# Kernel tuning notes

Hardware: AMD Instinct MI355X
Metric: run time of the kernel (lower is better)

Reference implementation:

```python
import jax
import jax.numpy as jnp
from jax import lax

D_MODEL = 1024
BATCH = 16
SEQ = 256
DEPTH = 4
DEC_BATCH = 4
DEC_SEQ = 1024
PAST_LEN = 256

GRID_W = 64
N_MIXERS = 3
N_MLA_LAYERS = (DEPTH + 2) // 3
N_GMLP_LAYERS = (DEPTH + 1) // 3
N_SWA_LAYERS = DEPTH // 3
ALPHA = (2.0 * DEPTH) ** 0.25
BETA = (8.0 * DEPTH) ** -0.25
MLA_HEADS = 8
MLA_Q_LORA = 384
MLA_KV_LORA = 256
MLA_NOPE = 128
MLA_ROPE = 64
MLA_V = 128
GM_FF = 6 * D_MODEL
GM_HALF = GM_FF // 2
GM_GROUPS = 8
CHUNK = 128
SWA_HEADS = 16
SWA_KV_HEADS = 4
SWA_HEAD_DIM = 64
WINDOW = 128
BAND = 128
N_EXPERTS = 16
EXPERT_FF = 2 * D_MODEL
EC_CAPACITY = 2
Q_BLOCK = 128
ROPE_BASE = 10000.0
NEG_INF = -1e30
EPS = 1e-6
F32 = jnp.float32


def rms_norm(x, gain):
    x32 = x.astype(F32)
    y = x32 * lax.rsqrt(jnp.mean(x32 * x32, axis=-1, keepdims=True) + EPS)
    return y.astype(x.dtype) * gain


def layer_norm(x, gain, bias=None):
    x32 = x.astype(F32)
    mu = jnp.mean(x32, axis=-1, keepdims=True)
    var = jnp.mean(jnp.square(x32 - mu), axis=-1, keepdims=True)
    y = ((x32 - mu) * lax.rsqrt(var + EPS)).astype(x.dtype) * gain
    return y if bias is None else y + bias


def modulation(cond, w, b):
    m = jax.nn.silu(cond) @ w + b
    return jnp.split(m[:, None, :], 6, axis=-1)


def axial_rope(x):
    L, d = x.shape[1], x.shape[-1]
    rows = L // GRID_W
    t_row = jnp.repeat(jnp.arange(rows), GRID_W).astype(F32)
    t_col = jnp.tile(jnp.arange(GRID_W), rows).astype(F32)
    n_freq = d // 4
    inv_freq = ROPE_BASE ** (-jnp.arange(n_freq, dtype=F32) / n_freq)

    def rot(xa, t):
        ang = t[:, None] * inv_freq[None, :]
        cos = jnp.cos(ang)[None, :, None, :]
        sin = jnp.sin(ang)[None, :, None, :]
        x1, x2 = jnp.split(xa, 2, axis=-1)
        return jnp.concatenate([x1 * cos - x2 * sin, x2 * cos + x1 * sin], axis=-1)

    xr, xc = jnp.split(x.astype(F32), 2, axis=-1)
    return jnp.concatenate([rot(xr, t_row), rot(xc, t_col)], axis=-1).astype(x.dtype)


def dense_attn(q, k, v, scale, sink=None):
    B, Lq, Hk, G, dk = q.shape
    nq = Lq // Q_BLOCK
    qb = jnp.moveaxis(q.reshape(B, nq, Q_BLOCK, Hk, G, dk), 1, 0)

    def one_block(qi):
        s = jnp.einsum('bqhgd,bkhd->bhgqk', qi, k).astype(F32) * scale
        if sink is not None:
            sk = jnp.broadcast_to(sink.astype(F32)[None, :, :, None, None], s.shape[:-1] + (1,))
            p = jax.nn.softmax(jnp.concatenate([s, sk], axis=-1), axis=-1)[..., :-1]
        else:
            p = jax.nn.softmax(s, axis=-1)
        return jnp.einsum('bhgqk,bkhd->bqhgd', p.astype(v.dtype), v)

    o = lax.map(one_block, qb)
    return jnp.moveaxis(o, 0, 1).reshape(B, Lq, Hk * G * v.shape[-1])


def window_attn(q, k, v, k_ctx, v_ctx, sink, scale):
    B, L, Hk, G, d = q.shape
    Lc = k_ctx.shape[1]
    nb = L // BAND
    qb = q.reshape(B, nb, BAND, Hk, G, d)

    def band(t):
        tp = jnp.pad(t, ((0, 0), (BAND, BAND), (0, 0), (0, 0))).reshape(B, nb + 2, BAND, Hk, t.shape[-1])
        return jnp.concatenate([tp[:, :-2], tp[:, 1:-1], tp[:, 2:]], axis=2)

    kb, vb = band(k), band(v)
    qi = jnp.arange(BAND)[:, None]
    kj = jnp.arange(3 * BAND)[None, :]
    rel = kj - BAND - qi
    kpos = jnp.arange(nb)[:, None, None] * BAND + kj[None] - BAND
    valid = (jnp.abs(rel) <= WINDOW)[None] & (kpos >= 0) & (kpos < L)

    s_loc = jnp.einsum('bnqhgd,bnkhd->bnhgqk', qb, kb).astype(F32) * scale
    s_loc = jnp.where(valid[None, :, None, None], s_loc, NEG_INF)
    s_ctx = jnp.einsum('bnqhgd,bchd->bnhgqc', qb, k_ctx).astype(F32) * scale
    s_sink = jnp.broadcast_to(sink.astype(F32)[None, None, :, :, None, None], s_loc.shape[:-1] + (1,))
    p = jax.nn.softmax(jnp.concatenate([s_loc, s_ctx, s_sink], axis=-1), axis=-1)
    p_loc = p[..., :3 * BAND].astype(v.dtype)
    p_ctx = p[..., 3 * BAND:3 * BAND + Lc].astype(v.dtype)
    o = (jnp.einsum('bnhgqk,bnkhd->bnqhgd', p_loc, vb)
         + jnp.einsum('bnhgqc,bchd->bnqhgd', p_ctx, v_ctx))
    return o.reshape(B, L, Hk * G * d)


def mla_project(h, w_in, q_gain, kv_gain, w_q_up):
    z = h @ w_in
    c_q, c_kv, k_pe = jnp.split(z, [MLA_Q_LORA, MLA_Q_LORA + MLA_KV_LORA], axis=-1)
    q = jnp.einsum('blr,rhd->blhd', rms_norm(c_q, q_gain), w_q_up)
    return q, rms_norm(c_kv, kv_gain), k_pe


def mla_keys_values(c_kv, k_pe, w_kv_up):
    kv = jnp.einsum('blr,rhd->blhd', c_kv, w_kv_up)
    k_nope, v = jnp.split(kv, [MLA_NOPE], axis=-1)
    k_rope = jnp.broadcast_to(k_pe[:, :, None, :], k_nope.shape[:3] + (MLA_ROPE,))
    return jnp.concatenate([k_nope, k_rope], axis=-1), v


def mla_context(h, w_in, q_gain, kv_gain, w_q_up, w_kv_up, w_out):
    q, c_kv, k_pe = mla_project(h, w_in, q_gain, kv_gain, w_q_up)
    k, v = mla_keys_values(c_kv, k_pe, w_kv_up)
    o = dense_attn(q[:, :, :, None, :], k, v, (MLA_NOPE + MLA_ROPE) ** -0.5)
    return o @ w_out, c_kv, k_pe


def mla_latent(h, ckv_ctx, kpe_ctx, w_in, q_gain, kv_gain, w_q_up, w_kv_up, w_out):
    q, c_kv, k_pe = mla_project(h, w_in, q_gain, kv_gain, w_q_up)
    q = jnp.concatenate([q[..., :MLA_NOPE], axial_rope(q[..., MLA_NOPE:])], axis=-1)
    k_pe = axial_rope(k_pe[:, :, None, :])[:, :, 0, :]
    k_lat, v_lat = mla_keys_values(c_kv, k_pe, w_kv_up)
    k_ctx, v_ctx = mla_keys_values(ckv_ctx, kpe_ctx, w_kv_up)
    k = jnp.concatenate([k_ctx, k_lat], axis=1)
    v = jnp.concatenate([v_ctx, v_lat], axis=1)
    o = dense_attn(q[:, :, :, None, :], k, v, (MLA_NOPE + MLA_ROPE) ** -0.5)
    return o @ w_out


def gmlp(h, w_in, v_gain, w_s, b_s, w_out):
    B, L, _ = h.shape
    z = jax.nn.gelu(h @ w_in)
    u, v = jnp.split(z, 2, axis=-1)
    v = layer_norm(v, v_gain)
    nc = L // CHUNK
    v = v.reshape(B, nc, CHUNK, GM_GROUPS, GM_HALF // GM_GROUPS)
    mixed = jnp.einsum('gnm,bkmgc->bkngc', w_s, v) + b_s.T[None, None, :, :, None]
    return (u * mixed.reshape(B, L, GM_HALF)) @ w_out


def swa_project(h, w_qkv):
    B, L, _ = h.shape
    qkv = h @ w_qkv
    q, k, v = jnp.split(qkv, [SWA_HEADS * SWA_HEAD_DIM, (SWA_HEADS + SWA_KV_HEADS) * SWA_HEAD_DIM], axis=-1)
    return (q.reshape(B, L, SWA_HEADS, SWA_HEAD_DIM),
            k.reshape(B, L, SWA_KV_HEADS, SWA_HEAD_DIM),
            v.reshape(B, L, SWA_KV_HEADS, SWA_HEAD_DIM))


def swa_context(h, w_qkv, sink, w_out):
    B, L, _ = h.shape
    q, k, v = swa_project(h, w_qkv)
    G = SWA_HEADS // SWA_KV_HEADS
    o = dense_attn(q.reshape(B, L, SWA_KV_HEADS, G, SWA_HEAD_DIM), k, v,
                   SWA_HEAD_DIM ** -0.5, sink.reshape(SWA_KV_HEADS, G))
    return o @ w_out, k, v


def swa_latent(h, k_ctx, v_ctx, w_qkv, sink, w_out):
    B, L, _ = h.shape
    q, k, v = swa_project(h, w_qkv)
    q, k = axial_rope(q), axial_rope(k)
    G = SWA_HEADS // SWA_KV_HEADS
    o = window_attn(q.reshape(B, L, SWA_KV_HEADS, G, SWA_HEAD_DIM), k, v, k_ctx, v_ctx,
                    sink.reshape(SWA_KV_HEADS, G), SWA_HEAD_DIM ** -0.5)
    return o @ w_out


def ec_moe(h, router, w_gate, w_up, w_down):
    x = h.reshape(-1, h.shape[-1])
    n_tok = x.shape[0]
    cap = EC_CAPACITY * n_tok // N_EXPERTS
    aff = jax.nn.softmax((x @ router).astype(F32), axis=-1)
    gate, idx = lax.top_k(aff.T, cap)
    xe = x[idx]
    hid = jax.nn.silu(jnp.einsum('ecd,edf->ecf', xe, w_gate)) * jnp.einsum('ecd,edf->ecf', xe, w_up)
    ye = jnp.einsum('ecf,efd->ecd', hid, w_down) * gate[..., None].astype(x.dtype)
    out = jnp.zeros_like(x).at[idx.reshape(-1)].add(ye.reshape(-1, x.shape[-1]))
    return out.reshape(h.shape)


def setup_inputs(seed: int = 0) -> dict:
    key = jax.random.key(seed)
    keys = jax.random.split(key, 40)
    counter = iter(range(40))

    def nrm(shape, scale=1.0):
        return jax.random.normal(keys[next(counter)], shape, F32) * scale

    d = D_MODEL
    return {
        'x_prompt': nrm((BATCH, SEQ, d)),
        'x_sample': nrm((DEC_BATCH, DEC_SEQ, d)),
        'cache_mla_ckv': nrm((DEC_BATCH, N_MLA_LAYERS, PAST_LEN, MLA_KV_LORA)),
        'cache_mla_kpe': nrm((DEC_BATCH, N_MLA_LAYERS, PAST_LEN, MLA_ROPE)),
        'cache_swa_k': nrm((DEC_BATCH, N_SWA_LAYERS, PAST_LEN, SWA_KV_HEADS, SWA_HEAD_DIM)),
        'cache_swa_v': nrm((DEC_BATCH, N_SWA_LAYERS, PAST_LEN, SWA_KV_HEADS, SWA_HEAD_DIM)),
        'c': nrm((DEC_BATCH, d)),
        'c_ctx': nrm((d,)),
        'mod_w': nrm((DEPTH, d, 6 * d), 0.5 * d ** -0.5),
        'mod_b': nrm((DEPTH, 6 * d), 0.02),
        'ln_gain': 1.0 + nrm((DEPTH, 2, d), 0.02),
        'ln_bias': nrm((DEPTH, 2, d), 0.02),
        'mla_w_in': nrm((N_MLA_LAYERS, d, MLA_Q_LORA + MLA_KV_LORA + MLA_ROPE), d ** -0.5),
        'mla_q_gain': 1.0 + nrm((N_MLA_LAYERS, MLA_Q_LORA), 0.02),
        'mla_kv_gain': 1.0 + nrm((N_MLA_LAYERS, MLA_KV_LORA), 0.02),
        'mla_w_q_up': nrm((N_MLA_LAYERS, MLA_Q_LORA, MLA_HEADS, MLA_NOPE + MLA_ROPE), MLA_Q_LORA ** -0.5),
        'mla_w_kv_up': nrm((N_MLA_LAYERS, MLA_KV_LORA, MLA_HEADS, MLA_NOPE + MLA_V), MLA_KV_LORA ** -0.5),
        'mla_w_out': nrm((N_MLA_LAYERS, MLA_HEADS * MLA_V, d), BETA * (MLA_HEADS * MLA_V) ** -0.5),
        'gm_w_in': nrm((N_GMLP_LAYERS, d, GM_FF), d ** -0.5),
        'gm_v_gain': 1.0 + nrm((N_GMLP_LAYERS, GM_HALF), 0.02),
        'gm_w_s': nrm((N_GMLP_LAYERS, GM_GROUPS, CHUNK, CHUNK), 0.5 * CHUNK ** -0.5),
        'gm_b_s': 1.0 + nrm((N_GMLP_LAYERS, GM_GROUPS, CHUNK), 0.1),
        'gm_w_out': nrm((N_GMLP_LAYERS, GM_HALF, d), BETA * GM_HALF ** -0.5),
        'swa_w_qkv': nrm((N_SWA_LAYERS, d, (SWA_HEADS + 2 * SWA_KV_HEADS) * SWA_HEAD_DIM), d ** -0.5),
        'swa_sink': nrm((N_SWA_LAYERS, SWA_HEADS), 0.5),
# ... rest of the reference not shown
```

## Files before the change

### kernel.hip

```cpp
#include <hip/hip_runtime.h>
#include <stdint.h>
#include <stdio.h>

#ifndef N_LAUNCH_PER_PHASE
#define N_LAUNCH_PER_PHASE 0
#endif

#define DEVI __device__ __forceinline__
#define LAS __attribute__((address_space(3)))
typedef unsigned short bf16_t;
typedef short bf16x8 __attribute__((ext_vector_type(8)));
typedef float f32x4 __attribute__((ext_vector_type(4)));
typedef float f32x2 __attribute__((ext_vector_type(2)));
typedef unsigned u32x4 __attribute__((ext_vector_type(4)));
typedef int i32x4 __attribute__((ext_vector_type(4)));
typedef unsigned u32x2 __attribute__((ext_vector_type(2)));
typedef LAS unsigned char lds_t;

constexpr int D = 1024;
constexpr int NTOK = 8192, NPR = 4096;
constexpr int NROWS_KV = 9216;
constexpr int DEPTH = 4;
constexpr float ALPHA_F = 1.681792830507429f;
constexpr float EPS_F = 1e-6f;
// ... 124 lines not shown
            const unsigned og = xb_add(&bar[XB_TOP], 1u);
            const unsigned tg = og / nx;
            if (og + 1u == (tg + 1u) * nx) xb_add(&bar[XB_TOPGEN], 1u);
            else XB_SPIN(xb_ld(&bar[XB_TOPGEN]) == tg, bar);
            __builtin_amdgcn_fence(__ATOMIC_ACQUIRE, "agent");
            xb_add(&bar[XB_XGEN(b.x)], 1u);
            asm volatile("s_waitcnt vmcnt(0)" ::: "memory");
        } else {
            XB_SPIN(xb_ld(&bar[XB_XGEN(b.x)]) == gen, bar);
            __builtin_amdgcn_fence(__ATOMIC_ACQUIRE, "agent");
            asm volatile("s_waitcnt vmcnt(0)" ::: "memory");
        }
    }
    __syncthreads();
}

typedef __bf16 bf16x2_t __attribute__((ext_vector_type(2)));
DEVI unsigned pk_bf16(float lo, float hi) {
    f32x2 f = {lo, hi}; bf16x2_t v = __builtin_convertvector(f, bf16x2_t); unsigned r; __builtin_memcpy(&r, &v, 4); return r; }
DEVI float bf_lo(unsigned w) { return __uint_as_float(w << 16); }
DEVI float bf_hi(unsigned w) { return __uint_as_float(w & 0xffff0000u); }
DEVI bf16x8 lds_ld128(lds_t* p) { return *(LAS bf16x8*)p; }
DEVI void lds_st128(lds_t* p, u32x4 v) { *(LAS u32x4*)p = v; }
DEVI int lane_id_fresh() { unsigned z = 0u; asm volatile("" : "+s"(z)); return (int)__builtin_amdgcn_mbcnt_hi(~0u, __builtin_amdgcn_mbcnt_lo(~0u, z)); }
DEVI float wave_sum(float v) {
#pragma unroll
    for (int o = 32; o >= 1; o >>= 1) v += __shfl_xor(v, o);
    return v;
}
DEVI float fexp2(float x) { return __builtin_amdgcn_exp2f(x); }
DEVI float frcp(float x) { return __builtin_amdgcn_rcpf(x); }
DEVI float silu_f(float x) { return x * frcp(1.0f + fexp2(-LOG2E * x)); }
DEVI float gelu_tanh_f(float x) {
    const float y = 0.7978845608028654f * (x + 0.044715f * x * x * x);
    const float e = fexp2((2.0f * LOG2E) * y);
    const float t = 1.0f - 2.0f * frcp(e + 1.0f);
    return 0.5f * x * (1.0f + t);
}
DEVI int cond_of_row(int row) { return row < NPR ? 0 : 1 + ((row - NPR) >> 10); }

struct Params {
    const float *x_prompt, *x_sample, *cache_ckv, *cache_kpe, *cache_k, *cache_v, *c, *c_ctx, *mod_w, *mod_b, *ln_gain, *ln_bias,
        *mla_w_in, *mla_q_gain, *mla_kv_gain, *mla_w_q_up, *mla_w_kv_up, *mla_w_out,
        *gm_w_in, *gm_v_gain, *gm_w_s, *gm_b_s, *gm_w_out, *swa_w_qkv, *swa_sink, *swa_w_out,
        *moe_router, *moe_w_gate, *moe_w_up, *moe_w_down;
    float* out;
    unsigned* bar;
    float *mod, *X0, *X1, *T, *Z, *GST, *AFF, *GATEV;
    bf16_t *H, *H2, *CQ, *CKV, *KPE, *Q, *KN, *VTP, *VTS, *O, *U, *GVT, *TT, *SK, *SVTP, *SVTS, *HID, *YE;
    bf16_t *WTI, *WTQ, *WTKV, *WTO, *WTGI, *WTGO, *WTSQ, *WTSO;
    int *SEL, *IDX;
    long long ph_lo, ph_hi;
};
constexpr size_t OUT_Y = 0;
constexpr size_t OUT_CKV = 8388608;
constexpr size_t OUT_KPE = OUT_CKV + 2097152;
constexpr size_t OUT_SK = OUT_KPE + 524288;
constexpr size_t OUT_SV = OUT_SK + 1048576;

DEVI const float* modp(const Params& p, int layer, int cnd, int which) { return p.mod + ((size_t)(layer * 5 + cnd) * 6 + which) * 1024; }

DEVI int swz(int row) { return ((row >> 1) & 7) ^ ((row >> 4) & 1); }
DEVI int img_off(int row, int chunk) { return row * 128 + ((chunk ^ swz(row)) << 4); }

template <int BM> struct XDma {
    static constexpr int NI = BM / 64;
    const bf16_t* base; unsigned off[NI];
    template <class RowFn> DEVI void init(const RowFn& rowfn, int tid) {
        const int w = tid >> 6, i = tid & 63;
        base = rowfn.base;
// ... 391 lines not shown
        const float v = cnd == 0 ? p.c_ctx[k] : p.c[(cnd - 1) * 1024 + k];
        sc[i] = silu_f(v);
    }
    __syncthreads();
    const int cg = tid & 31, kg = tid >> 5;
    for (int u = bid; u < DEPTH * 48; u += nblk) {
        const int l = u / 48, n0 = (u % 48) * 128;
        const float* w = p.mod_w + (size_t)l * 1024 * 6144 + n0 + 4 * cg;
        f32x4 a[5];
#pragma unroll
        for (int c = 0; c < 5; ++c) a[c] = (f32x4){0.f, 0.f, 0.f, 0.f};
#pragma unroll 8
        for (int kk = 0; kk < 64; ++kk) {
            const int k = kg * 64 + kk;
            const f32x4 wv = *(const f32x4*)(w + (size_t)k * 6144);
#pragma unroll
            for (int c = 0; c < 5; ++c) a[c] += wv * sc[c * 1024 + k];
        }
#pragma unroll
        for (int c = 0; c < 5; ++c) *(LAS f32x4*)(red + (kg * 5 + c) * 128 + 4 * cg) = a[c];
        __syncthreads();
        for (int i = tid; i < 5 * 128; i += NTHREADS) {
            const int c = i >> 7, n = i & 127;
            float s = 0.f;
#pragma unroll
            for (int q = 0; q < 16; ++q) s += red[(q * 5 + c) * 128 + n];
            p.mod[(size_t)(l * 5 + c) * 6144 + n0 + n] = s + p.mod_b[l * 6144 + n0 + n];
        }
        __syncthreads();
    }
}


DEVI void wconv_tile(const float* W, bf16_t* Wt, int K, int N, int tk, int tn, lds_t* lds, int tid) {
    LAS bf16_t* s = (LAS bf16_t*)lds;
    __syncthreads();
#pragma unroll
    for (int i = 0; i < 2; ++i) {
        const int c = tid + NTHREADS * i, k = c >> 4, n4 = (c & 15) * 4;
        const f32x4 v = *(const f32x4*)(W + (size_t)(tk * 64 + k) * N + tn * 64 + n4);
#pragma unroll
        for (int q = 0; q < 4; ++q) s[(n4 + q) * 72 + k] = (bf16_t)(pk_bf16(v[q], 0.f) & 0xffffu);
    }
    __syncthreads();
    { const int n = tid >> 3, kc = tid & 7;
      const u32x4 v = *(LAS u32x4*)(s + n * 72 + kc * 8);
      *(u32x4*)(Wt + (size_t)(tn * 64 + n) * K + tk * 64 + kc * 8) = v; }
}
DEVI void phase_wconv(const Params& p, lds_t* lds, int bid, int nblk, int tid) {
    for (int it = bid; it < 4352; it += nblk) {
        int r = it; const float* W; bf16_t* Wt; int K, N;
        if (r < 352) { const int j = r / 176; r %= 176; W = p.mla_w_in + (size_t)j * 1024 * 704; Wt = p.WTI + (size_t)j * 704 * 1024; K = 1024; N = 704; }
        else if ((r -= 352) < 288) { const int j = r / 144; r %= 144; W = p.mla_w_q_up + (size_t)j * 384 * 1536; Wt = p.WTQ + (size_t)j * 1536 * 384; K = 384; N = 1536; }
        else if ((r -= 288) < 256) { const int j = r / 128; r %= 128; W = p.mla_w_kv_up + (size_t)j * 256 * 2048; Wt = p.WTKV + (size_t)j * 2048 * 256; K = 256; N = 2048; }
        else if ((r -= 256) < 512) { const int j = r / 256; r %= 256; W = p.mla_w_out + (size_t)j * 1024 * 1024; Wt = p.WTO + (size_t)j * 1024 * 1024; K = 1024; N = 1024; }
        else if ((r -= 512) < 1536) { W = p.gm_w_in; Wt = p.WTGI; K = 1024; N = 6144; }
        else if ((r -= 1536) < 768) { W = p.gm_w_out; Wt = p.WTGO; K = 3072; N = 1024; }
        else if ((r -= 768) < 384) { W = p.swa_w_qkv; Wt = p.WTSQ; K = 1024; N = 1536; }
        else { r -= 384; W = p.swa_w_out; Wt = p.WTSO; K = 1024; N = 1024; }
        const int ntn = N / 64;
        wconv_tile(W, Wt, K, N, r / ntn, r % ntn, lds, tid);
    }
}

DEVI void phase_prep(const Params& p, int bid, int nblk, int tid) {
    const int lane = tid & 63, wave = tid >> 6;
    for (int row = bid * 8 + wave; row < NTOK; row += nblk * 8) {
        const float* src = row < NPR ? p.x_prompt + (size_t)row * D : p.x_sample + (size_t)(row - NPR) * D;
        const int cnd = cond_of_row(row);
        const float* sh = modp(p, 0, cnd, 0); const float* scl = modp(p, 0, cnd, 1);
#pragma unroll
        for (int i = 0; i < 4; ++i) {
            const int col = lane * 4 + 256 * i;
            const f32x4 v = *(const f32x4*)(src + col);
            const f32x4 s = *(const f32x4*)(scl + col), b = *(const f32x4*)(sh + col);
            const f32x4 h = v * (s + 1.0f) + b;
            u32x2 o; o.x = pk_bf16(h[0], h[1]); o.y = pk_bf16(h[2], h[3]);
            *(u32x2*)(p.H + (size_t)row * D + col) = o;
        }
    }
    for (int i = bid * NTHREADS + tid; i < 1024 * 64; i += nblk * NTHREADS) {
        const f32x4 v = *(const f32x4*)(p.cache_k + (size_t)i * 4);
        u32x2 o; o.x = pk_bf16(v[0], v[1]); o.y = pk_bf16(v[2], v[3]);
        *(u32x2*)(p.SK + (size_t)NTOK * 256 + (size_t)i * 4) = o;
    }
    for (int i = bid * NTHREADS + tid; i < 4 * 4 * 64 * 64; i += nblk * NTHREADS) {
        const int kg4 = i & 63, dv = (i >> 6) & 63, kvh = (i >> 12) & 3, b = i >> 14;
        float v[4];
#pragma unroll
        for (int q = 0; q < 4; ++q) v[q] = p.cache_v[((size_t)(b * 256 + kg4 * 4 + q) * 4 + kvh) * 64 + dv];
        u32x2 o; o.x = pk_bf16(v[0], v[1]); o.y = pk_bf16(v[2], v[3]);
        *(u32x2*)(p.SVTS + ((size_t)(b * 4 + kvh) * 64 + dv) * 1280 + kg4 * 4) = o;
    }
}

// ... 16 lines not shown
#pragma unroll
        for (int i = 0; i < 6; ++i) { q[i] = z[lane + 64 * i]; ss += q[i] * q[i]; }
        ss = wave_sum(ss);
        const float rq = rsqrtf(ss * (1.0f / 384.0f) + EPS_F);
#pragma unroll
        for (int i = 0; i < 6; ++i) p.CQ[(size_t)row * 384 + lane + 64 * i] = (bf16_t)(pk_bf16(q[i] * rq * qg[lane + 64 * i], 0.f) & 0xffffu);
        const f32x4 kv = *(const f32x4*)(z + 384 + lane * 4);
        float s2 = kv[0] * kv[0] + kv[1] * kv[1] + kv[2] * kv[2] + kv[3] * kv[3];
        s2 = wave_sum(s2);
        const float rk = rsqrtf(s2 * (1.0f / 256.0f) + EPS_F);
        const f32x4 gv = *(const f32x4*)(kg + lane * 4);
        const f32x4 kn = kv * rk * gv;
        { u32x2 o; o.x = pk_bf16(kn[0], kn[1]); o.y = pk_bf16(kn[2], kn[3]); *(u32x2*)(p.CKV + (size_t)row * 256 + lane * 4) = o; }
        float kp = z[640 + lane];
        if (row < NPR) {
            const int b = row >> 8, t = row & 255;
            *(f32x4*)(p.out + OUT_CKV + ((size_t)(b * 2 + j) * 256 + t) * 256 + lane * 4) = kn;
            p.out[OUT_KPE + ((size_t)(b * 2 + j) * 256 + t) * 64 + lane] = kp;
        } else {
            const int t = (row - NPR) & 1023;
            const int pos = lane < 32 ? (t >> 6) : (t & 63);
            const float cs = rope_tab[(pos * 16 + (lane & 15)) * 2], sn = rope_tab[(pos * 16 + (lane & 15)) * 2 + 1];
            const float other = __shfl_xor(kp, 16);
            kp = (lane & 16) ? (kp * cs + other * sn) : (kp * cs - other * sn);
        }
        p.KPE[(size_t)row * 64 + lane] = (bf16_t)(pk_bf16(kp, 0.f) & 0xffffu);
    }
}

DEVI void phase_ln_a(const Params& p, int layer, lds_t* lds, int bid, int nblk, int tid) {
    const int lane = tid & 63, wave = tid >> 6;
    LAS float* rt = (LAS float*)lds;
    const float* router = p.moe_router + (size_t)layer * 1024 * 16;
    __syncthreads();
    for (int i = tid; i < 4096; i += NTHREADS) {
        const f32x4 w = *(const f32x4*)(router + i * 4);
        const int k = i >> 2, e0 = (i & 3) * 4;
        rt[(e0 + 0) * 1024 + k] = w[0]; rt[(e0 + 1) * 1024 + k] = w[1]; rt[(e0 + 2) * 1024 + k] = w[2]; rt[(e0 + 3) * 1024 + k] = w[3];
    }
    __syncthreads();
    const float* lg = p.ln_gain + (layer * 2 + 0) * 1024; const float* lb = p.ln_bias + (layer * 2 + 0) * 1024;
    for (int r0 = (bid * 8 + wave) * 4; r0 < NTOK; r0 += nblk * 32) {
        const int cnd = cond_of_row(r0);
        const float* sh = modp(p, layer, cnd, 3); const float* scl = modp(p, layer, cnd, 4);
        f32x4 v[4][4];
        float mu[4], rs[4];
        const float* xin = (r0 < NPR ? p.x_prompt : p.x_sample - (size_t)NPR * D);
        const bf16_t* X0b = (const bf16_t*)p.X0;
        const bf16_t* Y0 = (const bf16_t*)p.T; const bf16_t* Y1 = Y0 + (size_t)NTOK * D;
#pragma unroll
        for (int j = 0; j < 4; ++j)
#pragma unroll
            for (int i = 0; i < 4; ++i) {
                const size_t o = (size_t)(r0 + j) * D + lane * 4 + 256 * i;
                const u32x2 ya = *(const u32x2*)(Y0 + o), yb = *(const u32x2*)(Y1 + o);
                f32x4 yv; yv[0] = bf_lo(ya.x) + bf_lo(yb.x); yv[1] = bf_hi(ya.x) + bf_hi(yb.x); yv[2] = bf_lo(ya.y) + bf_lo(yb.y); yv[3] = bf_hi(ya.y) + bf_hi(yb.y);
                f32x4 xr;
                if (layer) { const u32x2 xb = *(const u32x2*)(X0b + o); xr[0] = bf_lo(xb.x); xr[1] = bf_hi(xb.x); xr[2] = bf_lo(xb.y); xr[3] = bf_hi(xb.y); }
                else xr = *(const f32x4*)(xin + o);
                v[j][i] = xr * ALPHA_F + yv;
            }
#pragma unroll
        for (int j = 0; j < 4; ++j) { float s = 0.f;
#pragma unroll
            for (int i = 0; i < 4; ++i) s += (v[j][i][0] + v[j][i][1]) + (v[j][i][2] + v[j][i][3]);
            mu[j] = s; }
#pragma unroll
        for (int j = 0; j < 4; ++j) mu[j] = wave_sum(mu[j]) * (1.0f / 1024.0f);
#pragma unroll
        for (int j = 0; j < 4; ++j) { float q = 0.f;
#pragma unroll
            for (int i = 0; i < 4; ++i) { v[j][i] = v[j][i] - mu[j]; q += (v[j][i][0] * v[j][i][0] + v[j][i][1] * v[j][i][1]) + (v[j][i][2] * v[j][i][2] + v[j][i][3] * v[j][i][3]); }
            rs[j] = q; }
#pragma unroll
        for (int j = 0; j < 4; ++j) rs[j] = rsqrtf(wave_sum(rs[j]) * (1.0f / 1024.0f) + EPS_F);
        float lgt[4][16];
#pragma unroll
        for (int j = 0; j < 4; ++j)
#pragma unroll
            for (int e = 0; e < 16; ++e) lgt[j][e] = 0.f;
#pragma unroll
        for (int i = 0; i < 4; ++i) {
            const int col = lane * 4 + 256 * i;
            const f32x4 g4 = *(const f32x4*)(lg + col), b4 = *(const f32x4*)(lb + col), sc4 = *(const f32x4*)(scl + col) + 1.0f, sh4 = *(const f32x4*)(sh + col);
            f32x4 h[4];
#pragma unroll
            for (int j = 0; j < 4; ++j) {
                const f32x4 x = v[j][i] * rs[j] * g4 + b4;
                { u32x2 xo; xo.x = pk_bf16(x[0], x[1]); xo.y = pk_bf16(x[2], x[3]); *(u32x2*)((bf16_t*)p.X1 + (size_t)(r0 + j) * D + col) = xo; }
                h[j] = x * sc4 + sh4;
                u32x2 o; o.x = pk_bf16(h[j][0], h[j][1]); o.y = pk_bf16(h[j][2], h[j][3]);
                *(u32x2*)(p.H2 + (size_t)(r0 + j) * D + col) = o;
            }
#pragma unroll
            for (int e = 0; e < 16; ++e) {
                const f32x4 rw = *(LAS f32x4*)(rt + e * 1024 + col);
#pragma unroll
                for (int j = 0; j < 4; ++j) lgt[j][e] += (h[j][0] * rw[0] + h[j][1] * rw[1]) + (h[j][2] * rw[2] + h[j][3] * rw[3]);
                if ((e & 3) == 3) __builtin_amdgcn_sched_barrier(0);
            }
        }
        float r1[4];
#pragma unroll
        for (int j = 0; j < 4; ++j) {
            float r8[8], r4[4], r2[2];
            { const bool hi = (lane & 32) != 0;
#pragma unroll
              for (int i = 0; i < 8; ++i) { const float keep = hi ? lgt[j][8 + i] : lgt[j][i], send = hi ? lgt[j][i] : lgt[j][8 + i]; r8[i] = keep + __shfl_xor(send, 32); } }
// ... 27 lines not shown
    if (lane == 0) red[wave] = v;
    __syncthreads();
    return (red[0] + red[1]) + (red[2] + red[3]) + (red[4] + red[5]) + (red[6] + red[7]);
}
DEVI int block_excl_scan_i(int v, LAS int* red, int tid, int& total) {
    const int lane = tid & 63, wave = tid >> 6;
    int inc = v;
#pragma unroll
    for (int o = 1; o < 64; o <<= 1) { const int t = __shfl_up(inc, o); if (lane >= o) inc += t; }
    __syncthreads();
    if (lane == 63) red[wave] = inc;
    __syncthreads();
    int base = 0, tot = 0;
#pragma unroll
    for (int w = 0; w < 8; ++w) { const int c = red[w]; if (w < wave) base += c; tot += c; }
    total = tot;
    return base + inc - v;
}
DEVI int wave_sum_i(int v) {
#pragma unroll
    for (int o = 32; o > 0; o >>= 1) v += __shfl_xor(v, o);
    return v;
}
DEVI void phase_topk(const Params& p, lds_t* lds, int bid, int nblk, int tid) {
    LAS int* red = (LAS int*)lds;
    const int lane = tid & 63, wave = tid >> 6;
    for (int it = bid; it < 32; it += nblk) {
        const int grp = it >> 4, e = it & 15;
        const float* a = p.AFF + (size_t)e * NTOK + grp * 4096 + tid * 8;
        const f32x4 a0 = *(const f32x4*)a, a1 = *(const f32x4*)(a + 4);
        unsigned key[8];
#pragma unroll
        for (int i = 0; i < 4; ++i) { key[i] = __float_as_uint(a0[i]); key[4 + i] = __float_as_uint(a1[i]); }
        __syncthreads();
        unsigned thr = 0u;
        for (int lo = 30; lo >= 0; lo -= 2) {
            const unsigned c1 = thr | (1u << lo), c2 = thr | (2u << lo), c3 = thr | (3u << lo);
            int w1 = 0, w2 = 0, w3 = 0;
#pragma unroll
            for (int i = 0; i < 8; ++i) { w1 += __builtin_popcountll(__ballot(key[i] >= c1)); w2 += __builtin_popcountll(__ballot(key[i] >= c2)); w3 += __builtin_popcountll(__ballot(key[i] >= c3)); }
            const int c = w1 | (w2 << 10) | (w3 << 20);
            LAS int* r = red + ((lo >> 1) & 1) * 8;
            if (lane == 0) r[wave] = c;
            __syncthreads();
            int n1 = 0, n2 = 0, n3 = 0;
#pragma unroll
            for (int w = 0; w < 8; ++w) { const int v = r[w]; n1 += v & 1023; n2 += (v >> 10) & 1023; n3 += v >> 20; }
            thr = n3 >= 512 ? c3 : (n2 >= 512 ? c2 : (n1 >= 512 ? c1 : thr));
        }
        int cgt = 0, ceq = 0;
#pragma unroll
        for (int i = 0; i < 8; ++i) { cgt += key[i] > thr ? 1 : 0; ceq += key[i] == thr ? 1 : 0; }
        int both;
        const int pre = block_excl_scan_i(cgt | (ceq << 16), red + 16, tid, both);
        const int ngt = both & 0xffff;
        int tie_rank = pre >> 16;
        const int need = 512 - ngt;
        int sel[8], cs = 0;
#pragma unroll
        for (int i = 0; i < 8; ++i) {
            const bool eq = key[i] == thr;
            sel[i] = (key[i] > thr || (eq && tie_rank < need)) ? 1 : 0;
            tie_rank += eq ? 1 : 0; cs += sel[i];
        }
        int tot;
        int slot = block_excl_scan_i(cs, red + 24, tid, tot);
        int slv[8];
#pragma unroll
        for (int i = 0; i < 8; ++i) {
            const int t = grp * 4096 + tid * 8 + i;
            int sl = -1;
            if (sel[i]) { sl = grp * 512 + slot; ++slot; p.IDX[e * 1024 + sl] = t; p.GATEV[e * 1024 + sl] = __uint_as_float(key[i]); }
            slv[i] = sl;
        }
        {
            int* dst = p.SEL + (size_t)e * NTOK + grp * 4096 + tid * 8;
            i32x4 s0, s1; s0.x = slv[0]; s0.y = slv[1]; s0.z = slv[2]; s0.w = slv[3]; s1.x = slv[4]; s1.y = slv[5]; s1.z = slv[6]; s1.w = slv[7];
            *(i32x4*)dst = s0; *(i32x4*)(dst + 4) = s1;
        }
    }
}
// ... 563 lines not shown
}
DEVI void phase_swa_attn(const Params& p, lds_t* lds, int bid, int nblk, int tid) {
    for (int u = xcd_first_unit(bid, nblk); u < 1024; u += nblk) {
        const int w = u >> 8, idx = ((u >> 9) << 8) | (u & 255);
        if ((w & 1) == 0) {
            const int b = idx >> 7, hq = (idx >> 3) & 15, qt = idx & 7, kvh = hq >> 2;
            const int qs = qt * 128, qrow0 = NPR + b * 1024 + qs;
            const int lo = qs >= 128 ? qs - 128 : 0, hi = qs + 256 <= 1024 ? qs + 256 : 1024;
            KSrcSwa ks{p.SK, kvh};
            AttnSeg sg{4, NTOK + b * 256, 0, (hi - lo) >> 6, NPR + b * 1024 + lo, 256 + lo, lo};
            attn_unit<64, 64, true>(lds, p.Q + (size_t)qrow0 * 1024 + hq * 64, 1024, ks, p.SVTS + (size_t)(b * 4 + kvh) * 64 * 1280, 1280, sg, qs,
                                    p.swa_sink[hq] * LOG2E, true, p.O + (size_t)qrow0 * 1024 + hq * 64, 1024, tid);
        } else {
            const int b = idx >> 5, hq = (idx >> 1) & 15, qt = idx & 1, kvh = hq >> 2;
            const int qrow0 = b * 256 + qt * 128;
            KSrcSwa ks{p.SK, kvh};
            AttnSeg sg{0, 0, 0, 4, b * 256, 0, 0};
            attn_unit<64, 64, false>(lds, p.Q + (size_t)qrow0 * 1024 + hq * 64, 1024, ks, p.SVTP + (size_t)(b * 4 + kvh) * 64 * 256, 256, sg, 0,
                                     p.swa_sink[hq] * LOG2E, true, p.O + (size_t)qrow0 * 1024 + hq * 64, 1024, tid);
        }
    }
}

DEVI void phase_gm_spatial(const Params& p, lds_t* lds, int bid, int nblk, int tid) {
    const int lane = tid & 63, wave = tid >> 6, r16 = lane & 15, g = lane >> 4, wr = wave >> 2, wc = wave & 3;
    lds_t* aimg = lds;
    lds_t* vimg = lds + 32768;
    LAS float* mean = (LAS float*)(lds + 65536);
    LAS float* rstd = mean + 128;
    LAS float* biasp = rstd + 128;
    LAS float* bpart = biasp + 128;
    for (int u = xcd_first_unit(bid, nblk); u < 512; u += nblk) {
        const int chunk = u >> 3, grp = u & 7;
        __syncthreads();
        if (tid < 128) {
            const float* gs = p.GST + (size_t)(chunk * 128 + tid) * 48;
            float s = 0.f, q = 0.f;
            for (int i = 0; i < 24; ++i) { s += gs[2 * i]; q += gs[2 * i + 1]; }
            const float mu = s * (1.0f / 3072.0f);
            const float var = q * (1.0f / 3072.0f) - mu * mu;
            mean[tid] = mu; rstd[tid] = rsqrtf(fmaxf(var, 0.f) + EPS_F);
        }
        __syncthreads();
        {
            const int n = tid >> 2, mq = tid & 3;
            const float* ws = p.gm_w_s + ((size_t)grp * 128 + n) * 128 + mq * 32;
            float bp = 0.f;
#pragma unroll
            for (int c4 = 0; c4 < 4; ++c4) {
                const f32x4 w0 = *(const f32x4*)(ws + c4 * 8), w1 = *(const f32x4*)(ws + c4 * 8 + 4);
                const int m0 = mq * 32 + c4 * 8;
                float a[8];
#pragma unroll
                for (int i = 0; i < 4; ++i) { a[i] = w0[i] * rstd[m0 + i]; a[4 + i] = w1[i] * rstd[m0 + 4 + i]; }
                u32x4 v; v.x = pk_bf16(a[0], a[1]); v.y = pk_bf16(a[2], a[3]); v.z = pk_bf16(a[4], a[5]); v.w = pk_bf16(a[6], a[7]);
#pragma unroll
                for (int i = 0; i < 4; ++i) { const unsigned wd = i == 0 ? v.x : i == 1 ? v.y : i == 2 ? v.z : v.w; bp += bf_lo(wd) * mean[m0 + 2 * i] + bf_hi(wd) * mean[m0 + 2 * i + 1]; }
                const int kc = m0 >> 3;
                lds_st128(aimg + (kc >> 3) * 16384 + img_off(n, kc & 7), v);
            }
            bpart[mq * 128 + n] = bp;
        }
        __syncthreads();
        if (tid < 128) biasp[tid] = bpart[tid] + bpart[128 + tid] + bpart[256 + tid] + bpart[384 + tid];
        for (int cs = 0; cs < 3; ++cs) {
            __syncthreads();
            {
                const bf16_t* src = p.GVT + ((size_t)chunk * 3072 + grp * 384 + cs * 128) * 128;
#pragma unroll
                for (int i = 0; i < 4; ++i) { const int c = tid + NTHREADS * i, row = c >> 4, kc = c & 15;
                    const u32x4 v = *(const u32x4*)(src + (size_t)row * 128 + kc * 8);
                    lds_st128(vimg + (kc >> 3) * 16384 + img_off(row, kc & 7), v); }
            }
            __syncthreads();
            f32x4 acc[4][2];
#pragma unroll
            for (int i = 0; i < 4; ++i) { acc[i][0] = (f32x4){0.f, 0.f, 0.f, 0.f}; acc[i][1] = acc[i][0]; }
#pragma unroll
            for (int kh = 0; kh < 2; ++kh)
#pragma unroll
                for (int s = 0; s < 2; ++s) {
                    bf16x8 af[4], vf[2];
#pragma unroll
                    for (int mb = 0; mb < 4; ++mb) af[mb] = lds_ld128(aimg + kh * 16384 + img_off(wr * 64 + mb * 16 + r16, 4 * s + g));
#pragma unroll
                    for (int nb = 0; nb < 2; ++nb) vf[nb] = lds_ld128(vimg + kh * 16384 + img_off(wc * 32 + nb * 16 + r16, 4 * s + g));
#pragma unroll
                    for (int mb = 0; mb < 4; ++mb)
#pragma unroll
                        for (int nb = 0; nb < 2; ++nb) acc[mb][nb] = __builtin_amdgcn_mfma_f32_16x16x32_bf16(vf[nb], af[mb], acc[mb][nb], 0, 0, 0);
                }
#pragma unroll
            for (int mb = 0; mb < 4; ++mb) {
                const int n = wr * 64 + mb * 16 + r16;
                const float bp = biasp[n], bs = p.gm_b_s[grp * 128 + n];
                const size_t row = (size_t)chunk * 128 + n;
#pragma unroll
                for (int nb = 0; nb < 2; ++nb) {
                    const int col = grp * 384 + cs * 128 + wc * 32 + nb * 16 + 4 * g;
                    const f32x4 gn = *(const f32x4*)(p.gm_v_gain + col);
                    const u32x2 uw = *(const u32x2*)(p.U + row * 3072 + col);
                    f32x4 t;
                    t[0] = bf_lo(uw.x) * (gn[0] * (acc[mb][nb][0] - bp) + bs);
                    t[1] = bf_hi(uw.x) * (gn[1] * (acc[mb][nb][1] - bp) + bs);
                    t[2] = bf_lo(uw.y) * (gn[2] * (acc[mb][nb][2] - bp) + bs);
                    t[3] = bf_hi(uw.y) * (gn[3] * (acc[mb][nb][3] - bp) + bs);
                    st_bf16x4(p.TT + row * 3072 + col, t);
                }
            }
        }
    }
}

constexpr int N_PHASES = 2 + 10 * DEPTH;
__global__ void __launch_bounds__(NTHREADS, 2) fwd_kernel(Params p_kernarg) {
    extern __shared__ __attribute__((aligned(16))) unsigned char smem[];
    lds_t* lds = (lds_t*)smem;
    const int tid0 = threadIdx.x, bid0 = blockIdx.x, nblk0 = gridDim.x;
    const int wave0 = __builtin_amdgcn_readfirstlane(tid0 >> 6);
    volatile LAS unsigned* misc = (volatile LAS unsigned*)(lds + LDS_MAIN);
    if (tid0 == 0) { misc[0] = 0u; misc[1] = 0u; misc[2] = 0u; misc[3] = 0u; }
    __syncthreads();
    typedef const __attribute__((address_space(4))) Params* kparams_t;
    kparams_t pp = (kparams_t)__builtin_amdgcn_kernarg_segment_ptr();
    const int lo = (int)pp->ph_lo, hi = (int)pp->ph_hi;
    XcdBarrier bar; bar.bar = pp->bar; bar.x = 0; bar.st = misc;
    if (hi - lo > 1) bar = xcd_barrier_post(bar.bar, misc);
#define IN(k) (lo <= (k) && (k) < hi)
#ifndef REP_MASK
#define REP_MASK 0
#endif
#ifndef REP_N
#define REP_N 1
#endif
#define RUN(k, knext, cls, body) do { if (IN(k)) { { asm volatile("" : "+s"(pp)); Params p; __builtin_memcpy(&p, pp, sizeof(Params)); \
        unsigned zz = 0u; asm volatile("" : "+s"(zz)); int tid = wave0 * 64 + (int)__builtin_amdgcn_mbcnt_hi(~0u, __builtin_amdgcn_mbcnt_lo(~0u, zz)), bid = bid0, nblk = nblk0; asm volatile("" : "+v"(tid)); asm volatile("" : "+s"(bid), "+s"(nblk)); body; \
        if ((REP_MASK) & (cls)) { _Pragma("unroll 1") for (int rr = 0; rr < REP_N; ++rr) { asm volatile("" : "+v"(tid)); body; } } } if (IN(knext)) { xcd_barrier(bar); if ((REP_MASK) & 8192) xcd_barrier(bar); } } } while (0)
    RUN(0, 1, 64, { phase_modulation(p, lds, bid, nblk, tid); phase_wconv(p, lds, bid, nblk, tid); });
    RUN(1, 2, 512, phase_prep(p, bid, nblk, tid));
#pragma unroll 1
    for (int li = 0; li < DEPTH; ++li) {
        const int kind = li % 3, j = li / 3, base = 2 + 10 * li;
        if (kind == 0) {
            RUN(base + 0, base + 1, 32, phase_mla_win(p, j, lds, bid, nblk, tid));
            RUN(base + 1, base + 2, 1024, phase_mla_norm(p, j, bid, nblk, tid));
            RUN(base + 2, base + 3, 32768, phase_mla_up(p, j, lds, bid, nblk, tid));
            RUN(base + 3, base + 4, 16, phase_mla_attn(p, lds, bid, nblk, tid));
            RUN(base + 4, base + 5, 8, phase_out_proj(p, li, p.O, 1024, p.WTO + (size_t)j * 1024 * 1024, lds, bid, nblk, tid));
        } else if (kind == 1) {
            RUN(base + 0, base + 1, 4, phase_gm_win(p, lds, bid, nblk, tid));
            RUN(base + 1, base + 2, 128, phase_gm_spatial(p, lds, bid, nblk, tid));
            RUN(base + 2, base + 5, 8, phase_out_proj(p, li, p.TT, 3072, p.WTGO, lds, bid, nblk, tid));
        } else {
            RUN(base + 0, base + 1, 16384, phase_swa_qkv(p, lds, bid, nblk, tid));
            RUN(base + 1, base + 2, 16, phase_swa_attn(p, lds, bid, nblk, tid));
            RUN(base + 2, base + 5, 8, phase_out_proj(p, li, p.O, 1024, p.WTSO, lds, bid, nblk, tid));
        }
        RUN(base + 5, base + 6, 2048, phase_ln_a(p, li, lds, bid, nblk, tid));
        RUN(base + 6, base + 7, 256, phase_topk(p, lds, bid, nblk, tid));
        RUN(base + 7, base + 8, 1, phase_moe_up(p, li, lds, bid, nblk, tid));
        RUN(base + 8, base + 9, 2, phase_moe_down(p, li, lds, bid, nblk, tid));
        RUN(base + 9, base + 10, 4096, phase_ln_b(p, li, bid, nblk, tid));
    }
#undef IN
#undef RUN
}

#ifdef PROBE_V
__global__ void __launch_bounds__(NTHREADS, 2) probe_kernel(Params p) {
    extern __shared__ __attribute__((aligned(16))) unsigned char smem[];
    lds_t* lds = (lds_t*)smem;
    const int tid = threadIdx.x, bid = blockIdx.x, nblk = gridDim.x;
#if PROBE_V < 1000
    if (PROBE_V == 1) phase_mla_attn(p, lds, bid, nblk, tid);
    else if (PROBE_V == 2) phase_swa_attn(p, lds, bid, nblk, tid);
    else if (PROBE_V == 3) phase_gm_spatial(p, lds, bid, nblk, tid);
    else if (PROBE_V == 4) phase_ln_a(p, 3, lds, bid, nblk, tid);
    else if (PROBE_V == 5) phase_mla_up(p, 1, lds, bid, nblk, tid);
    else if (PROBE_V == 7) phase_moe_up<1>(p, 0, lds, bid, nblk, tid);
    else phase_moe_up<0>(p, 0, lds, bid, nblk, tid);
#else
    const int lane = tid & 63, wave = tid >> 6;
    const int u0 = xcd_first_unit(bid, nblk);
    f32x4 acc = (f32x4){0.f, 0.f, 0.f, 0.f};
    for (int u = u0; u < 1024; u += nblk) {
        const int e = u >> 6, w = u & 63, nt = w >> 2;
        const float* wp = p.moe_w_gate + (size_t)e * 1024 * 2048 + nt * 128 + 4 * lane + (size_t)(8 * wave) * 2048;
        const bf16_t* xp = p.H2 + (size_t)((u * 37 + wave * 8 + (lane >> 3)) & 8191) * 1024 + (lane & 7) * 8;
#pragma unroll 2
        for (int kt = 0; kt < 16; ++kt) {
            const float* q = wp + (size_t)((PROBE_V & 1) ? 0 : ((PROBE_V & 4) ? ((kt + (w & 3) * ((PROBE_V >> 4) & 7)) & 15) : ((PROBE_V & 8) ? (kt & 3) : kt))) * 64 * 2048;
#pragma unroll
// ... 73 lines not shown
```

Measured before the change: 2.141 ms.

## Stage weight conversion across layers, prefetch loads, and streamline topk and GELU

Weight transpose/bf16 conversion is split into per-layer stages. Only layer 0's weights are converted up front, and later stages run on idle blocks during the topk phase, so the work overlaps with it. The conversion loop now double-buffers its global loads and LDS tiles. The gMLP spatial phase prefetches the next chunk's V and U operands into registers, and ln_a defers the router staging so it overlaps with the row loads. Topk switches to LDS atomic counters per radix step, and GELU uses a simpler algebraic form. Together these add register pressure and extra LDS usage.

```diff
diff --git a/kernel.hip b/kernel.hip
--- a/kernel.hip
+++ b/kernel.hip
@@ -180,10 +180,9 @@
 DEVI float frcp(float x) { return __builtin_amdgcn_rcpf(x); }
 DEVI float silu_f(float x) { return x * frcp(1.0f + fexp2(-LOG2E * x)); }
 DEVI float gelu_tanh_f(float x) {
-    const float y = 0.7978845608028654f * (x + 0.044715f * x * x * x);
-    const float e = fexp2((2.0f * LOG2E) * y);
-    const float t = 1.0f - 2.0f * frcp(e + 1.0f);
-    return 0.5f * x * (1.0f + t);
+    const float t = __builtin_fmaf(x * x, 0.044715f, 1.0f);
+    const float e = fexp2((x * t) * (-2.0f * LOG2E * 0.7978845608028654f));
+    return x * frcp(1.0f + e);
 }
 DEVI int cond_of_row(int row) { return row < NPR ? 0 : 1 + ((row - NPR) >> 10); }
 
@@ -641,35 +640,55 @@
 }
 
 
-DEVI void wconv_tile(const float* W, bf16_t* Wt, int K, int N, int tk, int tn, lds_t* lds, int tid) {
-    LAS bf16_t* s = (LAS bf16_t*)lds;
+struct WcTile { const float* src; bf16_t* dst; int ldn, ldk; };
+DEVI WcTile wconv_decode(const Params& p, int it) {
+    int r = it; const float* W; bf16_t* Wt; int K, N;
+    if (r < 352) { const int j = r / 176; r %= 176; W = p.mla_w_in + (size_t)j * 1024 * 704; Wt = p.WTI + (size_t)j * 704 * 1024; K = 1024; N = 704; }
+    else if ((r -= 352) < 288) { const int j = r / 144; r %= 144; W = p.mla_w_q_up + (size_t)j * 384 * 1536; Wt = p.WTQ + (size_t)j * 1536 * 384; K = 384; N = 1536; }
+    else if ((r -= 288) < 256) { const int j = r / 128; r %= 128; W = p.mla_w_kv_up + (size_t)j * 256 * 2048; Wt = p.WTKV + (size_t)j * 2048 * 256; K = 256; N = 2048; }
+    else if ((r -= 256) < 512) { const int j = r / 256; r %= 256; W = p.mla_w_out + (size_t)j * 1024 * 1024; Wt = p.WTO + (size_t)j * 1024 * 1024; K = 1024; N = 1024; }
+    else if ((r -= 512) < 1536) { W = p.gm_w_in; Wt = p.WTGI; K = 1024; N = 6144; }
+    else if ((r -= 1536) < 768) { W = p.gm_w_out; Wt = p.WTGO; K = 3072; N = 1024; }
+    else if ((r -= 768) < 384) { W = p.swa_w_qkv; Wt = p.WTSQ; K = 1024; N = 1536; }
+    else { r -= 384; W = p.swa_w_out; Wt = p.WTSO; K = 1024; N = 1024; }
+    const int ntn = N / 64, tk = r / ntn, tn = r % ntn;
+    WcTile t; t.src = W + (size_t)(tk * 64) * N + tn * 64; t.dst = Wt + (size_t)(tn * 64) * K + tk * 64; t.ldn = N; t.ldk = K;
+    return t;
+}
+DEVI int wconv_stage_tiles(int st) { return st == 0 ? 704 : st == 1 ? 2304 : st == 2 ? 640 : 704; }
+DEVI int wconv_stage_tile(int st, int i) {
+    if (st == 1) return 1408 + i;
+    if (st == 2) return 3712 + i;
+    const int j = st == 0 ? 0 : 1;
+    if (i < 176) return j * 176 + i;
+    if (i < 320) return 352 + j * 144 + (i - 176);
+    if (i < 448) return 640 + j * 128 + (i - 320);
+    return 896 + j * 256 + (i - 448);
+}
+DEVI void phase_wconv(const Params& p, int st, lds_t* lds, int rank, int nrank, int tid) {
+    const int k0 = tid >> 4, n4 = (tid & 15) * 4;
+    const int ntile = wconv_stage_tiles(st), nblk = nrank;
+    int it = rank;
+#define WC_LOAD(T, A, B, idx) do { T = wconv_decode(p, wconv_stage_tile(st, (idx))); A = *(const f32x4*)(T.src + (size_t)k0 * T.ldn + n4); B = *(const f32x4*)(T.src + (size_t)(k0 + 32) * T.ldn + n4); } while (0)
+    WcTile t, t1; f32x4 v0, v1, w0, w1;
+    if (it < ntile) WC_LOAD(t, v0, v1, it);
+    if (it + nblk < ntile) WC_LOAD(t1, w0, w1, it + nblk);
     __syncthreads();
-#pragma unroll
-    for (int i = 0; i < 2; ++i) {
-        const int c = tid + NTHREADS * i, k = c >> 4, n4 = (c & 15) * 4;
-        const f32x4 v = *(const f32x4*)(W + (size_t)(tk * 64 + k) * N + tn * 64 + n4);
-#pragma unroll
-        for (int q = 0; q < 4; ++q) s[(n4 + q) * 72 + k] = (bf16_t)(pk_bf16(v[q], 0.f) & 0xffffu);
-    }
-    __syncthreads();
-    { const int n = tid >> 3, kc = tid & 7;
-      const u32x4 v = *(LAS u32x4*)(s + n * 72 + kc * 8);
-      *(u32x4*)(Wt + (size_t)(tn * 64 + n) * K + tk * 64 + kc * 8) = v; }
-}
-DEVI void phase_wconv(const Params& p, lds_t* lds, int bid, int nblk, int tid) {
-    for (int it = bid; it < 4352; it += nblk) {
-        int r = it; const float* W; bf16_t* Wt; int K, N;
-        if (r < 352) { const int j = r / 176; r %= 176; W = p.mla_w_in + (size_t)j * 1024 * 704; Wt = p.WTI + (size_t)j * 704 * 1024; K = 1024; N = 704; }
-        else if ((r -= 352) < 288) { const int j = r / 144; r %= 144; W = p.mla_w_q_up + (size_t)j * 384 * 1536; Wt = p.WTQ + (size_t)j * 1536 * 384; K = 384; N = 1536; }
-        else if ((r -= 288) < 256) { const int j = r / 128; r %= 128; W = p.mla_w_kv_up + (size_t)j * 256 * 2048; Wt = p.WTKV + (size_t)j * 2048 * 256; K = 256; N = 2048; }
-        else if ((r -= 256) < 512) { const int j = r / 256; r %= 256; W = p.mla_w_out + (size_t)j * 1024 * 1024; Wt = p.WTO + (size_t)j * 1024 * 1024; K = 1024; N = 1024; }
-        else if ((r -= 512) < 1536) { W = p.gm_w_in; Wt = p.WTGI; K = 1024; N = 6144; }
-        else if ((r -= 1536) < 768) { W = p.gm_w_out; Wt = p.WTGO; K = 3072; N = 1024; }
-        else if ((r -= 768) < 384) { W = p.swa_w_qkv; Wt = p.WTSQ; K = 1024; N = 1536; }
-        else { r -= 384; W = p.swa_w_out; Wt = p.WTSO; K = 1024; N = 1024; }
-        const int ntn = N / 64;
-        wconv_tile(W, Wt, K, N, r / ntn, r % ntn, lds, tid);
-    }
+    int b = 0;
+    for (; it < ntile; it += nblk) {
+        LAS bf16_t* s = (LAS bf16_t*)(lds + b * 9216);
+#pragma unroll
+        for (int q = 0; q < 4; ++q) { s[(n4 + q) * 72 + k0] = (bf16_t)(pk_bf16(v0[q], 0.f) & 0xffffu); s[(n4 + q) * 72 + k0 + 32] = (bf16_t)(pk_bf16(v1[q], 0.f) & 0xffffu); }
+        const WcTile c = t;
+        t = t1; v0 = w0; v1 = w1;
+        if (it + 2 * nblk < ntile) WC_LOAD(t1, w0, w1, it + 2 * nblk);
+        __syncthreads();
+        { const int n = tid >> 3, kc = tid & 7;
+          const u32x4 v = *(LAS u32x4*)(s + n * 72 + kc * 8);
+          *(u32x4*)(c.dst + (size_t)n * c.ldk + kc * 8) = v; }
+        b ^= 1;
+    }
+#undef WC_LOAD
 }
 
 DEVI void phase_prep(const Params& p, int bid, int nblk, int tid) {
@@ -752,19 +771,29 @@
     const int lane = tid & 63, wave = tid >> 6;
     LAS float* rt = (LAS float*)lds;
     const float* router = p.moe_router + (size_t)layer * 1024 * 16;
-    __syncthreads();
-    for (int i = tid; i < 4096; i += NTHREADS) {
-        const f32x4 w = *(const f32x4*)(router + i * 4);
-        const int k = i >> 2, e0 = (i & 3) * 4;
-        rt[(e0 + 0) * 1024 + k] = w[0]; rt[(e0 + 1) * 1024 + k] = w[1]; rt[(e0 + 2) * 1024 + k] = w[2]; rt[(e0 + 3) * 1024 + k] = w[3];
-    }
-    __syncthreads();
+    const bool all_busy = (nblk * 32 <= NTOK);
+    bool staged = false;
+    if (!all_busy) {
+        __syncthreads();
+        for (int i = tid; i < 4096; i += NTHREADS) {
+            const f32x4 w = *(const f32x4*)(router + i * 4);
+            const int k = i >> 2, e0 = (i & 3) * 4;
+            rt[(e0 + 0) * 1024 + k] = w[0]; rt[(e0 + 1) * 1024 + k] = w[1]; rt[(e0 + 2) * 1024 + k] = w[2]; rt[(e0 + 3) * 1024 + k] = w[3];
+        }
+        __syncthreads();
+        staged = true;
+    }
     const float* lg = p.ln_gain + (layer * 2 + 0) * 1024; const float* lb = p.ln_bias + (layer * 2 + 0) * 1024;
     for (int r0 = (bid * 8 + wave) * 4; r0 < NTOK; r0 += nblk * 32) {
         const int cnd = cond_of_row(r0);
         const float* sh = modp(p, layer, cnd, 3); const float* scl = modp(p, layer, cnd, 4);
         f32x4 v[4][4];
         float mu[4], rs[4];
+        f32x4 rw8[8];
+        if (!staged) {
+#pragma unroll
+            for (int q = 0; q < 8; ++q) rw8[q] = *(const f32x4*)(router + (tid + NTHREADS * q) * 4);
+        }
         const float* xin = (r0 < NPR ? p.x_prompt : p.x_sample - (size_t)NPR * D);
         const bf16_t* X0b = (const bf16_t*)p.X0;
         const bf16_t* Y0 = (const bf16_t*)p.T; const bf16_t* Y1 = Y0 + (size_t)NTOK * D;
@@ -794,6 +823,14 @@
             rs[j] = q; }
 #pragma unroll
         for (int j = 0; j < 4; ++j) rs[j] = rsqrtf(wave_sum(rs[j]) * (1.0f / 1024.0f) + EPS_F);
+        if (!staged) {
+            __syncthreads();
+#pragma unroll
+            for (int q = 0; q < 8; ++q) { const int i = tid + NTHREADS * q, k = i >> 2, e0 = (i & 3) * 4;
+                rt[(e0 + 0) * 1024 + k] = rw8[q][0]; rt[(e0 + 1) * 1024 + k] = rw8[q][1]; rt[(e0 + 2) * 1024 + k] = rw8[q][2]; rt[(e0 + 3) * 1024 + k] = rw8[q][3]; }
+            __syncthreads();
+            staged = true;
+        }
         float lgt[4][16];
 #pragma unroll
         for (int j = 0; j < 4; ++j)
@@ -887,21 +924,25 @@
         unsigned key[8];
 #pragma unroll
         for (int i = 0; i < 4; ++i) { key[i] = __float_as_uint(a0[i]); key[4 + i] = __float_as_uint(a1[i]); }
+        LAS int* cnt = red + 32;
+        __syncthreads();
+        if (tid < 64) cnt[tid] = 0;
         __syncthreads();
         unsigned thr = 0u;
-        for (int lo = 30; lo >= 0; lo -= 2) {
+        for (int lo = 28; lo >= 0; lo -= 2) {
             const unsigned c1 = thr | (1u << lo), c2 = thr | (2u << lo), c3 = thr | (3u << lo);
             int w1 = 0, w2 = 0, w3 = 0;
 #pragma unroll
             for (int i = 0; i < 8; ++i) { w1 += __builtin_popcountll(__ballot(key[i] >= c1)); w2 += __builtin_popcountll(__ballot(key[i] >= c2)); w3 += __builtin_popcountll(__ballot(key[i] >= c3)); }
-            const int c = w1 | (w2 << 10) | (w3 << 20);
-            LAS int* r = red + ((lo >> 1) & 1) * 8;
-            if (lane == 0) r[wave] = c;
+            LAS int* r = cnt + ((30 - lo) >> 1) * 4;
+            if (lane == 0) {
+                __hip_atomic_fetch_add(r + 0, w1, __ATOMIC_RELAXED, __HIP_MEMORY_SCOPE_WORKGROUP);
+                __hip_atomic_fetch_add(r + 1, w2, __ATOMIC_RELAXED, __HIP_MEMORY_SCOPE_WORKGROUP);
+                __hip_atomic_fetch_add(r + 2, w3, __ATOMIC_RELAXED, __HIP_MEMORY_SCOPE_WORKGROUP);
+            }
             __syncthreads();
-            int n1 = 0, n2 = 0, n3 = 0;
-#pragma unroll
-            for (int w = 0; w < 8; ++w) { const int v = r[w]; n1 += v & 1023; n2 += (v >> 10) & 1023; n3 += v >> 20; }
-            thr = n3 >= 512 ? c3 : (n2 >= 512 ? c2 : (n1 >= 512 ? c1 : thr));
+            const i32x4 n = *(LAS i32x4*)r;
+            thr = n.z >= 512 ? c3 : (n.y >= 512 ? c2 : (n.x >= 512 ? c1 : thr));
         }
         int cgt = 0, ceq = 0;
 #pragma unroll
@@ -1531,6 +1572,12 @@
     LAS float* bpart = biasp + 128;
     for (int u = xcd_first_unit(bid, nblk); u < 512; u += nblk) {
         const int chunk = u >> 3, grp = u & 7;
+        u32x4 vt[4]; u32x2 uw[4][2];
+#define GS_LOAD_VT(cs_) do { const bf16_t* src_ = p.GVT + ((size_t)chunk * 3072 + grp * 384 + (cs_) * 128) * 128; \
+            _Pragma("unroll") for (int i = 0; i < 4; ++i) { const int c_ = tid + NTHREADS * i; vt[i] = *(const u32x4*)(src_ + (size_t)(c_ >> 4) * 128 + (c_ & 15) * 8); } } while (0)
+#define GS_LOAD_U(cs_) do { _Pragma("unroll") for (int mb = 0; mb < 4; ++mb) _Pragma("unroll") for (int nb = 0; nb < 2; ++nb) \
+            uw[mb][nb] = *(const u32x2*)(p.U + ((size_t)chunk * 128 + wr * 64 + mb * 16 + r16) * 3072 + grp * 384 + (cs_) * 128 + wc * 32 + nb * 16 + 4 * g); } while (0)
+        GS_LOAD_VT(0); GS_LOAD_U(0);
         __syncthreads();
         if (tid < 128) {
             const float* gs = p.GST + (size_t)(chunk * 128 + tid) * 48;
@@ -1565,11 +1612,10 @@
         for (int cs = 0; cs < 3; ++cs) {
             __syncthreads();
             {
-                const bf16_t* src = p.GVT + ((size_t)chunk * 3072 + grp * 384 + cs * 128) * 128;
 #pragma unroll
                 for (int i = 0; i < 4; ++i) { const int c = tid + NTHREADS * i, row = c >> 4, kc = c & 15;
-                    const u32x4 v = *(const u32x4*)(src + (size_t)row * 128 + kc * 8);
-                    lds_st128(vimg + (kc >> 3) * 16384 + img_off(row, kc & 7), v); }
+                    lds_st128(vimg + (kc >> 3) * 16384 + img_off(row, kc & 7), vt[i]); }
+                if (cs < 2) GS_LOAD_VT(cs + 1);
             }
             __syncthreads();
             f32x4 acc[4][2];
@@ -1598,16 +1644,19 @@
                 for (int nb = 0; nb < 2; ++nb) {
                     const int col = grp * 384 + cs * 128 + wc * 32 + nb * 16 + 4 * g;
                     const f32x4 gn = *(const f32x4*)(p.gm_v_gain + col);
-                    const u32x2 uw = *(const u32x2*)(p.U + row * 3072 + col);
+                    const u32x2 uq = uw[mb][nb];
                     f32x4 t;
-                    t[0] = bf_lo(uw.x) * (gn[0] * (acc[mb][nb][0] - bp) + bs);
-                    t[1] = bf_hi(uw.x) * (gn[1] * (acc[mb][nb][1] - bp) + bs);
-                    t[2] = bf_lo(uw.y) * (gn[2] * (acc[mb][nb][2] - bp) + bs);
-                    t[3] = bf_hi(uw.y) * (gn[3] * (acc[mb][nb][3] - bp) + bs);
+                    t[0] = bf_lo(uq.x) * (gn[0] * (acc[mb][nb][0] - bp) + bs);
+                    t[1] = bf_hi(uq.x) * (gn[1] * (acc[mb][nb][1] - bp) + bs);
+                    t[2] = bf_lo(uq.y) * (gn[2] * (acc[mb][nb][2] - bp) + bs);
+                    t[3] = bf_hi(uq.y) * (gn[3] * (acc[mb][nb][3] - bp) + bs);
                     st_bf16x4(p.TT + row * 3072 + col, t);
                 }
             }
-        }
+            if (cs < 2) GS_LOAD_U(cs + 1);
+        }
+#undef GS_LOAD_VT
+#undef GS_LOAD_U
     }
 }
 
@@ -1635,7 +1684,7 @@
 #define RUN(k, knext, cls, body) do { if (IN(k)) { { asm volatile("" : "+s"(pp)); Params p; __builtin_memcpy(&p, pp, sizeof(Params)); \
         unsigned zz = 0u; asm volatile("" : "+s"(zz)); int tid = wave0 * 64 + (int)__builtin_amdgcn_mbcnt_hi(~0u, __builtin_amdgcn_mbcnt_lo(~0u, zz)), bid = bid0, nblk = nblk0; asm volatile("" : "+v"(tid)); asm volatile("" : "+s"(bid), "+s"(nblk)); body; \
         if ((REP_MASK) & (cls)) { _Pragma("unroll 1") for (int rr = 0; rr < REP_N; ++rr) { asm volatile("" : "+v"(tid)); body; } } } if (IN(knext)) { xcd_barrier(bar); if ((REP_MASK) & 8192) xcd_barrier(bar); } } } while (0)
-    RUN(0, 1, 64, { phase_modulation(p, lds, bid, nblk, tid); phase_wconv(p, lds, bid, nblk, tid); });
+    RUN(0, 1, 64, { phase_modulation(p, lds, bid, nblk, tid); phase_wconv(p, 0, lds, bid, nblk, tid); });
     RUN(1, 2, 512, phase_prep(p, bid, nblk, tid));
 #pragma unroll 1
     for (int li = 0; li < DEPTH; ++li) {
@@ -1656,7 +1705,8 @@
             RUN(base + 2, base + 5, 8, phase_out_proj(p, li, p.O, 1024, p.WTSO, lds, bid, nblk, tid));
         }
         RUN(base + 5, base + 6, 2048, phase_ln_a(p, li, lds, bid, nblk, tid));
-        RUN(base + 6, base + 7, 256, phase_topk(p, lds, bid, nblk, tid));
+        RUN(base + 6, base + 7, 256, { phase_topk(p, lds, bid, nblk, tid);
+            if (li < DEPTH - 1) { if (nblk > 32) { if (bid >= 32) phase_wconv(p, li + 1, lds, bid - 32, nblk - 32, tid); } else phase_wconv(p, li + 1, lds, bid, nblk, tid); } });
         RUN(base + 7, base + 8, 1, phase_moe_up(p, li, lds, bid, nblk, tid));
         RUN(base + 8, base + 9, 2, phase_moe_down(p, li, lds, bid, nblk, tid));
         RUN(base + 9, base + 10, 4096, phase_ln_b(p, li, bid, nblk, tid));
```

New measurement: 2.095 ms. 1.02x faster.
